# Optimization experiments

Hardware: AMD Instinct MI355X
Metric: run time of the kernel (lower is better)

## Reference

```python
import math
import jax, jax.numpy as jnp
from jax import lax

D_MODEL = 1024
BATCH = 4
SEQ = 4096
DEPTH = 2
DEC_BATCH = 128
DEC_SEQ = 1
PAST_LEN = 2048
PAGE_SIZE = 128

HEAD_DIM = 64
N_NSA_HEADS = (D_MODEL // 2) // HEAD_DIM
N_NSA_KV = N_NSA_HEADS // 4
NSA_GROUP = N_NSA_HEADS // N_NSA_KV
N_GDN_HEADS = (D_MODEL // 2) // HEAD_DIM
NSA_WIDTH = N_NSA_HEADS * HEAD_DIM
GDN_WIDTH = N_GDN_HEADS * HEAD_DIM
MIX_WIDTH = NSA_WIDTH + GDN_WIDTH
KV_WIDTH = N_NSA_KV * HEAD_DIM
GDN_QKV = 3 * GDN_WIDTH
CMP_BLOCK = 32
SLC_BLOCK = 64
TOP_N = 16
N_LOCAL = 2
WINDOW = 512
Q_BLOCK = 128
GDN_CHUNK = 64
GDN_CONV = 4
FFN_CONV = 3
D_FF = ((8 * D_MODEL // 3 + 127) // 128) * 128
PLE_DIM = 256
LN_EPS = 1e-5
RMS_EPS = 1e-6
DN_ALPHA = (2 * DEPTH) ** 0.25
DN_BETA = (8 * DEPTH) ** -0.25
NEG = -1e30

C_Q = 0
C_KV = C_Q + NSA_WIDTH
C_WIN = C_KV + 4 * KV_WIDTH
C_GATE = C_WIN + 2 * KV_WIDTH
C_GQKV = C_GATE + 3 * N_NSA_HEADS
C_GA = C_GQKV + GDN_QKV
C_GB = C_GA + N_GDN_HEADS
C_GZ = C_GB + N_GDN_HEADS
IN_WIDTH = C_GZ + GDN_WIDTH
V_COLS = ((C_KV + KV_WIDTH, C_KV + 2 * KV_WIDTH), (C_KV + 3 * KV_WIDTH, C_WIN),
          (C_WIN + KV_WIDTH, C_GATE), (C_GQKV + 2 * GDN_WIDTH, C_GA))


def alibi_slopes():
    return 2.0 ** (-8.0 * jnp.arange(1, N_NSA_HEADS + 1, dtype=jnp.float32) / N_NSA_HEADS)


def layer_norm(x, g, b):
    xf = x.astype(jnp.float32)
    mu = xf.mean(-1, keepdims=True)
    var = jnp.square(xf - mu).mean(-1, keepdims=True)
    return ((xf - mu) * lax.rsqrt(var + LN_EPS) * g.astype(jnp.float32) + b.astype(jnp.float32)).astype(x.dtype)


def causal_dwconv(x, buf, w):
    xp = jnp.concatenate([buf.astype(x.dtype), x], axis=1)
    y = lax.conv_general_dilated(xp, w[:, None, :].astype(x.dtype), window_strides=(1,), padding='VALID',
                                 dimension_numbers=('NWC', 'WIO', 'NWC'), feature_group_count=x.shape[-1])
    return y, xp[:, -(w.shape[0] - 1):]


def compress_blocks(rows, pe, phi):
    B, Lp, Hk, D = rows.shape
    blk = rows.reshape(B, Lp // CMP_BLOCK, CMP_BLOCK, Hk, D) + pe[None, None, :, None, :]
    return jnp.einsum('bnhd,de->bnhe', blk.mean(axis=2), phi)


def nsa_block(q, q_pos, kc, vc, ks_blk, vs_blk):
    B, Tq, H, D = q.shape
    Nc, Ns = kc.shape[1], ks_blk.shape[2]
    qg = q.reshape(B, Tq, N_NSA_KV, NSA_GROUP, D)
    sl = alibi_slopes().reshape(N_NSA_KV, NSA_GROUP)
    scale = D ** -0.5
    qpf = q_pos.astype(jnp.float32)
    c_end = jnp.arange(Nc) * CMP_BLOCK + (CMP_BLOCK - 1)
    c_mid = jnp.arange(Nc, dtype=jnp.float32) * CMP_BLOCK + (CMP_BLOCK - 1) / 2
    c_mask = c_end[None, :] <= q_pos[:, None]
    s = jnp.einsum('btngd,bcnd->bngtc', qg, kc).astype(jnp.float32) * scale
    s = s - sl[None, :, :, None, None] * (qpf[:, None] - c_mid[None, :])[None, None, None]
    p = jax.nn.softmax(jnp.where(c_mask, s, NEG), axis=-1) * c_mask
    o_cmp = jnp.einsum('bngtc,bcnd->btngd', p.astype(vc.dtype), vc)
    imp = p.sum(axis=2).reshape(B, N_NSA_KV, Tq, Ns, SLC_BLOCK // CMP_BLOCK).sum(-1)
    blk = jnp.arange(Ns)
    cur = q_pos // SLC_BLOCK
    future = blk[None, :] > cur[:, None]
    forced = (blk[None, :] == 0) | (((cur[:, None] - blk[None, :]) < N_LOCAL) & ~future)
    score = jnp.where(future, -jnp.inf, jnp.where(forced, jnp.inf, imp))
    k_eff = min(TOP_N, Ns)
    _, idx = lax.top_k(score, k_eff)
    b_i = jnp.arange(B)[:, None, None, None]
    h_i = jnp.arange(N_NSA_KV)[None, :, None, None]
    kg = ks_blk[b_i, h_i, idx]
    vg = vs_blk[b_i, h_i, idx]
    tok = idx[..., None] * SLC_BLOCK + jnp.arange(SLC_BLOCK)
    dist = q_pos[None, None, :, None, None] - tok
    valid = dist >= 0
    s2 = jnp.einsum('btngd,bntksd->bngtks', qg, kg).astype(jnp.float32) * scale
    s2 = s2 - sl[None, :, :, None, None, None] * dist.astype(jnp.float32)[:, :, None]
    s2 = jnp.where(valid[:, :, None], s2, NEG).reshape(B, N_NSA_KV, NSA_GROUP, Tq, k_eff * SLC_BLOCK)
    p2 = jax.nn.softmax(s2, axis=-1).reshape(B, N_NSA_KV, NSA_GROUP, Tq, k_eff, SLC_BLOCK)
    o_slc = jnp.einsum('bngtks,bntksd->btngd', p2.astype(vg.dtype), vg)
    return o_cmp.reshape(B, Tq, H, D), o_slc.reshape(B, Tq, H, D)


def window_attend(q, q_pos, k, v, k_pos):
    B, NB, Tb, H, D = q.shape
    qg = q.reshape(B, NB, Tb, N_NSA_KV, NSA_GROUP, D)
    sl = alibi_slopes().reshape(N_NSA_KV, NSA_GROUP)
    s = jnp.einsum('bjtngd,bjsnd->bjngts', qg, k).astype(jnp.float32) * (D ** -0.5)
    dist = q_pos[:, :, None] - k_pos[:, None, :]
    mask = (dist >= 0) & (dist < WINDOW) & (k_pos[:, None, :] >= 0)
    s = s - sl[None, None, :, :, None, None] * dist.astype(jnp.float32)[None, :, None, None]
    p = jax.nn.softmax(jnp.where(mask[None, :, None, None], s, NEG), axis=-1)
    o = jnp.einsum('bjngts,bjsnd->bjtngd', p.astype(v.dtype), v)
    return o.reshape(B, NB, Tb, H, D)


def gated_delta_chunked(q, k, v, g, beta, S0):
    B, T, H, D = q.shape
    C = GDN_CHUNK
    Tp = -(-T // C) * C

    def prep(a):
        a = jnp.pad(a, [(0, 0), (0, Tp - T)] + [(0, 0)] * (a.ndim - 2))
        a = a.reshape((B, Tp // C, C) + a.shape[2:])
        return jnp.moveaxis(jnp.moveaxis(a, 3, 2), 1, 0)

    q, k, v, g, beta = prep(q), prep(k), prep(v), prep(g), prep(beta)
    gc = jnp.cumsum(g, axis=-1)
    ar = jnp.arange(C)
    diff = gc[..., :, None] - gc[..., None, :]
    dec_strict = jnp.exp(jnp.where(ar[:, None] > ar[None, :], diff, -jnp.inf))
    dec_incl = jnp.exp(jnp.where(ar[:, None] >= ar[None, :], diff, -jnp.inf))
    kb = k * beta[..., None]
    A = jnp.einsum('nbhid,nbhjd->nbhij', kb, k) * dec_strict + jnp.eye(C, dtype=jnp.float32)
    rhs = jnp.concatenate([v * beta[..., None], kb * jnp.exp(gc)[..., None]], axis=-1)
    X = lax.linalg.triangular_solve(A, rhs, left_side=True, lower=True)
    val, kcd = X[..., :D], X[..., D:]
    inner = jnp.einsum('nbhid,nbhjd->nbhij', q, k) * dec_incl
    qg = q * jnp.exp(gc)[..., None]
    glast = gc[..., -1]
    kend = k * jnp.exp(glast[..., None] - gc)[..., None]

    def step(S, xs):
        val_c, kcd_c, inner_c, qg_c, kend_c, gl = xs
        vn = val_c - jnp.einsum('bhcd,bhde->bhce', kcd_c, S)
        o = jnp.einsum('bhcd,bhde->bhce', qg_c, S) + jnp.einsum('bhij,bhje->bhie', inner_c, vn)
        S = S * jnp.exp(gl)[..., None, None] + jnp.einsum('bhcd,bhce->bhde', kend_c, vn)
        return S, o

    S, o = lax.scan(step, S0, (val, kcd, inner, qg, kend, glast))
    o = jnp.moveaxis(jnp.moveaxis(o, 0, 1), 2, 3).reshape(B, Tp, H, D)[:, :T]
    return o, S


def l2norm(x):
    return x * lax.rsqrt(jnp.sum(x * x, axis=-1, keepdims=True) + RMS_EPS)


def trunk_layer(x, p, kv_past, win_buf, gdn_state, gdn_buf, ffn_buf,
                w_in, nsa_pe, nsa_phi, gdn_conv_w, gdn_A_log, gdn_dt_bias, gdn_norm_w, w_out,
                ln_g, ln_b, ffn_w_up, ffn_conv_w, ffn_w_down, ple_w_proj, ple_w_gate):
    B, T, _ = x.shape
    H, Hk, D = N_NSA_HEADS, N_NSA_KV, HEAD_DIM
    f32 = jnp.float32
    past = 0 if kv_past is None else kv_past.shape[1]
    q_pos = past + jnp.arange(T, dtype=jnp.int32)
    h = x @ w_in
    q = h[..., C_Q:C_KV].reshape(B, T, H, D)
    kv_new = h[..., C_KV:C_WIN].reshape(B, T, 4, Hk, D)
    win_new = h[..., C_WIN:C_GATE].reshape(B, T, 2, Hk, D)
    gates = jax.nn.sigmoid(h[..., C_GATE:C_GQKV]).reshape(B, T, H, 3)
    kv_all = kv_new if kv_past is None else jnp.concatenate([kv_past.astype(kv_new.dtype), kv_new], axis=1)
    L = kv_all.shape[1]
    Lp = -(-L // SLC_BLOCK) * SLC_BLOCK
    kv_all = jnp.pad(kv_all, ((0, 0), (0, Lp - L), (0, 0), (0, 0), (0, 0)))
    kc = compress_blocks(kv_all[:, :, 0], nsa_pe[0], nsa_phi[0])
    vc = compress_blocks(kv_all[:, :, 1], nsa_pe[1], nsa_phi[1])
    sel = kv_all[:, :, 2:4].reshape(B, Lp // SLC_BLOCK, SLC_BLOCK, 2, Hk, D).transpose(3, 0, 4, 1, 2, 5)
    ks_blk, vs_blk = sel[0], sel[1]
    if T > Q_BLOCK and T % Q_BLOCK == 0:
        nb = T // Q_BLOCK
        o_cmp, o_slc = lax.map(lambda a: nsa_block(a[0], a[1], kc, vc, ks_blk, vs_blk),
                               (q.reshape(B, nb, Q_BLOCK, H, D).swapaxes(0, 1), q_pos.reshape(nb, Q_BLOCK)))
        o_cmp = o_cmp.swapaxes(0, 1).reshape(B, T, H, D)
        o_slc = o_slc.swapaxes(0, 1).reshape(B, T, H, D)
    else:
        o_cmp, o_slc = nsa_block(q, q_pos, kc, vc, ks_blk, vs_blk)
    if win_buf is None:
        nb = T // Q_BLOCK
        nw = WINDOW // Q_BLOCK + 1
        wp = jnp.pad(win_new, ((0, 0), (WINDOW, 0), (0, 0), (0, 0), (0, 0))).reshape(B, nb + nw - 1, Q_BLOCK, 2, Hk, D)
        wk = jnp.stack([wp[:, i:i + nb] for i in range(nw)], axis=2).reshape(B, nb, nw * Q_BLOCK, 2, Hk, D)
        k_pos = jnp.arange(nb)[:, None] * Q_BLOCK - WINDOW + jnp.arange(nw * Q_BLOCK)[None, :]
        o_win = window_attend(q.reshape(B, nb, Q_BLOCK, H, D), q_pos.reshape(nb, Q_BLOCK),
                              wk[:, :, :, 0], wk[:, :, :, 1], k_pos)
        new_win = win_new[:, -min(WINDOW, T):]
    else:
        wb = win_buf.shape[1]
        wk = jnp.concatenate([win_buf.astype(win_new.dtype), win_new], axis=1)
        k_pos = past - wb + jnp.arange(wb + T)
        o_win = window_attend(q[:, None], q_pos[None], wk[:, None, :, 0], wk[:, None, :, 1], k_pos[None])
# ... rest of the reference not shown
```

## Files before the change

### kernel.hip

```cpp
#define PROBE_DBL 0
#include <hip/hip_runtime.h>
#include <cstdio>
#include <cstdint>
namespace pg8 {
#define PG8_LAS __attribute__((address_space(3)))
typedef unsigned short bf16_t;
typedef short bf16x8 __attribute__((ext_vector_type(8)));
typedef float f32x4 __attribute__((ext_vector_type(4)));
typedef unsigned u32x4 __attribute__((ext_vector_type(4)));
constexpr int BM = 256, BK = 64, HALF = 128, HTB = HALF * BK * 2  , STAGE_BYTES = 8 * HTB, NXCD = 8, WGM = 8;

__host__ __device__ __forceinline__ int lds_byte(int r, int c) { const int st = (r >> 4) * 2 + (c >> 5), rr = r & 15, cc = c & 31, ob = rr * 64 + cc * 2; return st * 1024 + (ob ^ (((ob >> 9) & 1) << 5)); }
__host__ __device__ __forceinline__ void stage_rc(int b, int& R, int& C) { const int st = b / 1024, sb = b % 1024, swz = sb ^ (((sb >> 9) & 1) << 5); R = (st >> 1) * 16 + swz / 64; C = (st & 1) * 32 + (swz % 64) / 2; }
__host__ __device__ __forceinline__ int perm32(int rho) { const int n = rho >> 4, i = rho & 15; return 8 * (i >> 2) + 4 * n + (i & 3); }

struct Unit { int pm, pn; };
struct Gemm { const bf16_t* A; const bf16_t* Bt; int M, N, K; };

struct StaticOrder {
    int nM, nN, nwg, G, c;
    __host__ __device__ void init(int M, int N, int G_, int c_) { nM = M / BM; nN = N / BM; nwg = nM * nN; G = G_; c = c_; }
    __host__ __device__ bool next(int i, Unit& u) const {
        const long L = (long)i * G + c; if (L >= nwg) return false;
        int wgid = (int)L; { const int q = nwg / NXCD, r = nwg % NXCD, xcd = wgid % NXCD, off = wgid / NXCD; wgid = (xcd < r ? xcd * (q + 1) : r * (q + 1) + (xcd - r) * q) + off; }
// ... 968 lines not shown
    const bf16* H = (const bf16*)(AWS + WS_H);
    const float* pe = (const float*)AIN(I_PE) + (size_t)l * 2 * 32 * 64; const float* phi = (const float*)AIN(I_PHI) + (size_t)l * 2 * 64 * 64;
    const int type = lane >> 5, d0 = (lane & 15) * 4;
    f32x4 acc = (f32x4){0.f, 0.f, 0.f, 0.f};
    u32x2 xr[32];
#pragma unroll
    for (int i = 0; i < 32; ++i) xr[i] = *(const u32x2*)(H + (size_t)(b * SEQ + cb * 32 + i) * HW + HKV + lane * 4);
#pragma unroll
    for (int i = 0; i < 32; ++i) { const f32x4 pv = *(const f32x4*)(pe + (type * 32 + i) * 64 + d0);
        acc[0] += __uint_as_float(xr[i].x << 16) + pv[0]; acc[1] += __uint_as_float(xr[i].x & 0xffff0000u) + pv[1]; acc[2] += __uint_as_float(xr[i].y << 16) + pv[2]; acc[3] += __uint_as_float(xr[i].y & 0xffff0000u) + pv[3]; }
    wave_lds_sync(); *(LAS f32x4*)(meanb + lane * 4) = acc * (1.f / 32.f); wave_lds_sync();
    float o[4];
#define PHIG(t_, d_) phi[((t_) * 64 + (d_)) * 64 + lane]
    P3_MATVEC(o, meanb, PHIG);
#undef PHIG
    bf16* KCB = (bf16*)(AWS + WS_KCB); bf16* VCB = (bf16*)(AWS + WS_VCB); const size_t ob = ((size_t)(b * 128 + cb) * 2) * 64 + lane;
    KCB[ob] = (bf16)f2bf(o[0]); KCB[ob + 64] = (bf16)f2bf(o[1]); VCB[ob] = (bf16)f2bf(o[2]); VCB[ob + 64] = (bf16)f2bf(o[3]);
}
__device__ __forceinline__ void p3_copy_chunk(const Ctx& c, int l, int kind, int chunk, int lane) {
    const bf16* H = (const bf16*)(AWS + WS_H);
    const int nun = kind == 0 ? DB * 512 : (kind == 1 ? 4 * 512 : (kind == 2 ? DB * 3 * 6 : 4 * 3 * 6));
    float* dstb = AOUT + (kind == 0 ? O_WINS + (size_t)l * DB * 512 * 256 : (kind == 1 ? O_WINP + (size_t)l * 4 * 512 * 256 : (kind == 2 ? O_GCS + (size_t)l * DB * 3 * GQKV : O_GCP + (size_t)l * 4 * 3 * GQKV)));
    const float* sw = (const float*)AIN(I_SWIN) + (size_t)l * DB * 512 * 256; const float* sgc = (const float*)AIN(I_SGCONV) + (size_t)l * DB * 3 * GQKV;
    f32x4 v[8];
#pragma unroll 1
    for (int h8 = 0; h8 < 4; ++h8) {
#pragma unroll
        for (int i = 0; i < 8; ++i) { const int u = chunk * 32 + h8 * 8 + i; v[i] = (f32x4){0.f, 0.f, 0.f, 0.f};
            if (u < nun) {
                const float* fs = nullptr; const bf16* bs = nullptr;
                if (kind == 0) { const int r = u & 511, b = u >> 9; if (r < 511) fs = sw + (size_t)(u + 1) * 256; else bs = H + (size_t)(MPR + b) * HW + HWIN; }
                else if (kind == 1) { const int r = u & 511, b = u >> 9; bs = H + (size_t)(b * SEQ + SEQ - 512 + r) * HW + HWIN; }
                else if (kind == 2) { const int seg = u % 6, row = u / 6, r = row % 3, b = row / 3; if (r < 2) fs = sgc + ((size_t)b * 3 + r + 1) * GQKV + seg * 256; else bs = H + (size_t)(MPR + b) * HW + HGQKV + seg * 256; }
                else { const int seg = u % 6, row = u / 6, r = row % 3, b = row / 3; bs = H + (size_t)(b * SEQ + SEQ - 3 + r) * HW + HGQKV + seg * 256; }
                if (fs) v[i] = *(const f32x4*)(fs + lane * 4);
                else { const u32x2 w = *(const u32x2*)(bs + lane * 4); v[i] = (f32x4){__uint_as_float(w.x << 16), __uint_as_float(w.x & 0xffff0000u), __uint_as_float(w.y << 16), __uint_as_float(w.y & 0xffff0000u)}; } } }
#pragma unroll
        for (int i = 0; i < 8; ++i) { const int u = chunk * 32 + h8 * 8 + i; if (u < nun) *(f32x4*)(dstb + (size_t)u * 256 + lane * 4) = v[i]; }
    }
}
constexpr int P3L_KC = 0, P3L_VC = 64 * 2 * 65 * 4, P3L_PHI = 2 * P3L_VC, P3L_MEAN = P3L_PHI + 32768, P3L_WV = P3L_MEAN + 8 * 1024, P3L_END = P3L_WV + 2 * 4096;
static_assert(P3L_END <= RING_BYTES, "p3 LDS");
__device__ __forceinline__ void p3_sample_seq(const Ctx& c, int l, int b) {
    LAS unsigned char* lds = c.lds; const int lane = c.lane, wid = c.wave;
    LAS float* KCl = (LAS float*)(lds + P3L_KC); LAS float* VCl = (LAS float*)(lds + P3L_VC); LAS float* PHI = (LAS float*)(lds + P3L_PHI); LAS float* meanb = (LAS float*)(lds + P3L_MEAN + wid * 1024);
    const float* pe = (const float*)AIN(I_PE) + (size_t)l * 2 * 32 * 64; const float* phi = (const float*)AIN(I_PHI) + (size_t)l * 2 * 64 * 64;
    const int* ptab = (const int*)AIN(I_PTAB); const float* cache = (const float*)AIN(I_CACHE) + (size_t)l * NPOOL * 128 * 512;
    for (int i = c.tid; i < 2048; i += 512) *(LAS f32x4*)(PHI + 4 * i) = *(const f32x4*)(phi + 4 * i);
    const int type = lane >> 5, d0 = (lane & 15) * 4;
    f32x4 pes = (f32x4){0.f, 0.f, 0.f, 0.f};
#pragma unroll 8
    for (int i = 0; i < 32; ++i) pes += *(const f32x4*)(pe + (type * 32 + i) * 64 + d0);
    __syncthreads();
#pragma unroll 1
    for (int cb = wid; cb < 64; cb += 8) {
        const int page = ptab[b * NPG + (cb >> 2)]; const float* src = cache + ((size_t)page * 128 + (cb & 3) * 32) * 512 + lane * 4;
        f32x4 acc = pes;
#pragma unroll 1
        for (int h = 0; h < 2; ++h) { f32x4 xr[16];
#pragma unroll
            for (int i = 0; i < 16; ++i) xr[i] = *(const f32x4*)(src + (size_t)(h * 16 + i) * 512);
#pragma unroll
            for (int i = 0; i < 16; ++i) acc += xr[i]; }
        wave_lds_sync(); *(LAS f32x4*)(meanb + lane * 4) = acc * (1.f / 32.f); wave_lds_sync();
        float o[4];
#define PHIL(t_, d_) PHI[((t_) * 64 + (d_)) * 64 + lane]
        P3_MATVEC(o, meanb, PHIL);
#undef PHIL
        KCl[(cb * 2 + 0) * 65 + lane] = o[0]; KCl[(cb * 2 + 1) * 65 + lane] = o[1]; VCl[(cb * 2 + 0) * 65 + lane] = o[2]; VCl[(cb * 2 + 1) * 65 + lane] = o[3];
    }
    __syncthreads();
    if (wid < 2) {
        const int n = wid, row = MPR + b; LAS float* wl = (LAS float*)(lds + P3L_WV + wid * 4096); LAS float* qbuf = wl; LAS float* pbuf = wl + 256; LAS float* impbuf = wl + 512;
        const bf16* H = (const bf16*)(AWS + WS_H);
        { f32x4 qv;
#pragma unroll
          for (int g = 0; g < 4; ++g) qv[g] = bf2f(H[(size_t)row * HW + HQ + (n * 4 + g) * 64 + lane]);
          *(LAS f32x4*)(qbuf + lane * 4) = qv; wave_lds_sync(); }
        float dot[4] = {0.f, 0.f, 0.f, 0.f}; const LAS float* kr = KCl + (lane * 2 + n) * 65;
#pragma unroll 8
        for (int d = 0; d < 64; ++d) { const float kv = kr[d]; const f32x4 q4 = *(const LAS f32x4*)(qbuf + d * 4);
#pragma unroll
            for (int g = 0; g < 4; ++g) dot[g] += kv * q4[g]; }
        const float dist = (float)PASTL - (32.f * (float)lane + 15.5f);
        f32x4 p; float imp = 0.f;
        float c8 = 0.125f; asm volatile("" : "+v"(c8));
#pragma unroll
        for (int g = 0; g < 4; ++g) { const float sv = dot[g] * c8 - exp2f(-(float)(n * 4 + g + 1)) * dist; const float mx = wave_max(sv); const float e = __expf(sv - mx); const float sum = wave_sum(e); p[g] = e / sum; imp += p[g]; }
        impbuf[lane] = imp; impbuf[64 + lane] = 0.f; *(LAS f32x4*)(pbuf + lane * 4) = p; wave_lds_sync();
        const unsigned long long mask = select_blocks(impbuf, lane, PASTL >> 6);
        float o[4] = {0.f, 0.f, 0.f, 0.f};
#pragma unroll 8
        for (int cc = 0; cc < 64; ++cc) { const float vv = VCl[(cc * 2 + n) * 65 + lane]; const f32x4 pc = *(const LAS f32x4*)(pbuf + cc * 4);
#pragma unroll
            for (int g = 0; g < 4; ++g) o[g] += pc[g] * vv; }
        if (lane == 0) ((unsigned long long*)(AWS + WS_SMASK))[b * 2 + n] = mask;
        float* oc = (float*)(AWS + WS_OCMP) + (size_t)(b * 2 + n) * 256;
#pragma unroll
        for (int g = 0; g < 4; ++g) oc[g * 64 + lane] = o[g];
    }
    __syncthreads();
}
__device__ __forceinline__ void p3_prep(const Ctx& c0, int l, int rep = 0) {
    const Ctx c = relaunder(c0);
    const int lane = c.lane;
    for (int b = c.bid; b < DB; b += c.G) p3_sample_seq(c, l, b);
    constexpr int N_A = MPR / 8, N_B = DB * 8, N_C = 4 * 128, N_D0 = DB * 512 / 32, N_D1 = 4 * 512 / 32, N_D2 = (DB * 3 * 6 + 31) / 32, N_D3 = (4 * 3 * 6 + 31) / 32;
    constexpr int E_A = N_A, E_B = E_A + N_B, E_C = E_B + N_C, E_D0 = E_C + N_D0, E_D1 = E_D0 + N_D1, E_D2 = E_D1 + N_D2, E_D3 = E_D2 + N_D3;
    unsigned* head = c.ctl + (l ? CW_P1 : CW_P0) + rep * 1024;
    LAS float* meanb = (LAS float*)(c.lds + c.wave * 4096);
    for (;;) {
        unsigned base = 0;
        if (lane == 0) base = __hip_atomic_fetch_add(head, 2u, __ATOMIC_RELAXED, __HIP_MEMORY_SCOPE_AGENT);
        base = (unsigned)__builtin_amdgcn_readfirstlane((int)base);
        if (base >= (unsigned)E_D3) break;
#pragma unroll 1
        for (int k = 0; k < 2; ++k) { const int it = (int)base + k; if (it >= E_D3) break;
            if (it < E_A) p3_gdn_rows(c, l, it, lane);
            else if (it < E_B) p3_gdn_sample(c, l, it - E_A, lane);
            else if (it < E_C) p3_cmp_prompt(c, l, it - E_B, meanb, lane);
            else if (it < E_D0) p3_copy_chunk(c, l, 0, it - E_C, lane);
            else if (it < E_D1) p3_copy_chunk(c, l, 1, it - E_D0, lane);
            else if (it < E_D2) p3_copy_chunk(c, l, 2, it - E_D1, lane);
            else p3_copy_chunk(c, l, 3, it - E_D2, lane); }
    }
}
__device__ __forceinline__ void sample_part(const Ctx& c, int l, int it, LAS float* wl, int lane) {
    const int p = it % 25, bn = it / 25, n = bn & 1, b = bn >> 1, row = MPR + b;
    LAS float* qbuf = wl; LAS float* pbuf = wl + 256;
    const bf16* H = (const bf16*)(AWS + WS_H);
    float slope[4];
#pragma unroll
    for (int g = 0; g < 4; ++g) slope[g] = exp2f(-(float)(n * 4 + g + 1));
    { f32x4 qv;
#pragma unroll
      for (int g = 0; g < 4; ++g) qv[g] = bf2f(H[(size_t)row * HW + HQ + (n * 4 + g) * 64 + lane]);
      wave_lds_sync(); *(LAS f32x4*)(qbuf + lane * 4) = qv; wave_lds_sync(); }
    OSm st; os_init(st);
    bool active = true, isb = false, valid = true; float dist = 0.f; const float* kpf = nullptr; const bf16* kpb = nullptr;
    if (p < 16) {
        const unsigned long long* mp = (const unsigned long long*)(AWS + WS_SMASK) + bn; unsigned long long mask = *mp;
        mask = ((unsigned long long)(unsigned)__builtin_amdgcn_readfirstlane((int)(unsigned)(mask >> 32)) << 32) | (unsigned)__builtin_amdgcn_readfirstlane((int)(unsigned)mask);
        for (int k = 0; k < p; ++k) mask &= mask - 1;
        if (!mask) active = false;
        else { const int j = __builtin_ctzll(mask);
            if (j < 32) { const int page = ((const int*)AIN(I_PTAB))[b * NPG + (j >> 1)]; kpf = (const float*)AIN(I_CACHE) + (size_t)l * NPOOL * 128 * 512 + ((size_t)page * 128 + (j & 1) * 64 + lane) * 512 + 256 + n * 64; dist = (float)(PASTL - (j * 64 + lane)); }
            else { isb = true; kpb = H + (size_t)row * HW + HKV + 256 + n * 64; valid = (lane == 0); } }
    } else if (p < 24) {
        const int i = 1 + (p - 16) * 64 + lane; const int ic = i > 511 ? 511 : i;
        kpf = (const float*)AIN(I_SWIN) + ((size_t)l * DB + b) * 512 * 256 + (size_t)ic * 256 + n * 64; valid = (i <= 511); dist = (float)(512 - i);
    } else { isb = true; kpb = H + (size_t)row * HW + HWIN + n * 64; valid = (lane == 0); }
    if (active) { if (isb) attend_block<bf16>(st, kpb, kpb + 128, valid, dist, qbuf, pbuf, lane, slope); else attend_block<float>(st, kpf, kpf + 128, valid, dist, qbuf, pbuf, lane, slope); }
    float* pt = (float*)(AWS + WS_PART) + (size_t)it * 264;
    if (lane == 0) { *(f32x4*)pt = (f32x4){st.m[0], st.m[1], st.m[2], st.m[3]}; *(f32x4*)(pt + 4) = (f32x4){st.l[0], st.l[1], st.l[2], st.l[3]}; }
#pragma unroll
    for (int g = 0; g < 4; ++g) pt[8 + g * 64 + lane] = st.o[g];
}
__device__ __forceinline__ void sample_combine(const Ctx& c, int l, int bn, int lane) {
    const int n = bn & 1, b = bn >> 1, row = MPR + b;
    const float* pt = (const float*)(AWS + WS_PART) + (size_t)bn * 25 * 264; const float* HS = (const float*)(AWS + WS_HS); const float* oc = (const float*)(AWS + WS_OCMP) + (size_t)bn * 256;
    float res[2][4];
#pragma unroll
    for (int br = 0; br < 2; ++br) { const int p0 = br ? 16 : 0, np = br ? 9 : 16;
        float M[4] = {NEGV, NEGV, NEGV, NEGV};
#pragma unroll 4
        for (int k = 0; k < np; ++k) { const f32x4 mv = *(const f32x4*)(pt + (size_t)(p0 + k) * 264);
#pragma unroll
            for (int g = 0; g < 4; ++g) M[g] = fmaxf(M[g], mv[g]); }
        float L[4] = {0.f, 0.f, 0.f, 0.f}, O[4] = {0.f, 0.f, 0.f, 0.f};
#pragma unroll 4
        for (int k = 0; k < np; ++k) { const float* pp = pt + (size_t)(p0 + k) * 264; const f32x4 mv = *(const f32x4*)pp, lv = *(const f32x4*)(pp + 4);
#pragma unroll
            for (int g = 0; g < 4; ++g) { const float f = __expf(mv[g] - M[g]); L[g] += lv[g] * f; O[g] += pp[8 + g * 64 + lane] * f; } }
#pragma unroll
        for (int g = 0; g < 4; ++g) res[br][g] = L[g] > 0.f ? O[g] / L[g] : 0.f; }
    bf16* MIX = (bf16*)(AWS + WS_MIX);
#pragma unroll
    for (int g = 0; g < 4; ++g) { const int hq = n * 4 + g; const float* gp = HS + (size_t)row * 64 + hq * 3;
        MIX[(size_t)row * DM + hq * 64 + lane] = (bf16)f2bf(sigmoidf_(gp[0]) * oc[g * 64 + lane] + sigmoidf_(gp[1]) * res[0][g] + sigmoidf_(gp[2]) * res[1][g]); }
}
__device__ __forceinline__ void p4_mixers(const Ctx& c0, int l, int rep = 0) {
    const Ctx c = relaunder(c0);
    LAS float* wl = (LAS float*)(c.lds + c.wave * 4096);
    const int lane = c.lane;
    if (!(rep && (AIN_DBL & 32))) {
        if (c.bid < 64 && c.wave < 4) { const int ci = c.bid * 4 + c.wave; gdn_chain8(c, l, ci >> 6, (ci >> 3) & 7, ci & 7, (LAS float*)(c.lds + 32768 + c.wave * 20480), lane); }
        else if (c.bid >= 64) {
            unsigned* head = c.ctl + (l ? CW_Q1 : CW_Q0) + rep * 1024;
            constexpr int N_GS = DB * 8, N_NS = DB * 2 * 25, N_ALL = N_GS + N_NS;
            for (;;) {
                unsigned it = 0;
                if (lane == 0) it = __hip_atomic_fetch_add(head, 1u, __ATOMIC_RELAXED, __HIP_MEMORY_SCOPE_AGENT);
                it = (unsigned)__builtin_amdgcn_readfirstlane((int)it);
                if (it >= (unsigned)N_ALL) break;
                if (it < (unsigned)N_NS) sample_part(c, l, (int)it, wl, lane);
                else { const int k = (int)it - N_NS; gdn_item_sample(c, l, k >> 3, k & 7, wl, lane); }
            }
        }
        __syncthreads();
    }
    {
        volatile LAS unsigned* slot = (volatile LAS unsigned*)(c.lds - CTLB + MISC_OFF + 64);
        for (;;) {
            if (c.wave == 0 && hw_lane() == 0) { unsigned* head = c.ctl + (l ? CW_U1 : CW_U0) + rep * 1024; *slot = __hip_atomic_fetch_add(head, 1u, __ATOMIC_RELAXED, __HIP_MEMORY_SCOPE_AGENT); }
            __syncthreads();
            const unsigned u = *slot;
            __syncthreads();
            if (u >= 512u) break;
            nsa_unit(c, l, (int)(u >> 1) & 3, (int)u & 1, 63 - (int)(u >> 3));
        }
    }
}

__device__ __forceinline__ void p_ln(const Ctx& c0, int l, int which, bool final_out) {
    const Ctx c = relaunder(c0);
    const int gw = c.bid * 8 + c.wave, NGW = c.G * 8, lane = c.lane;
    const float* T1 = (const float*)(AWS + WS_T1); float* XF = (float*)(AWS + WS_XF); bf16* XB = (bf16*)(AWS + WS_XB);
    const float* g = (const float*)AIN(I_LNG) + (size_t)(l * 3 + which) * DM; const float* bb = (const float*)AIN(I_LNB) + (size_t)(l * 3 + which) * DM;
    f32x4 gv[4], bv[4];
#pragma unroll
    for (int j = 0; j < 4; ++j) { gv[j] = *(const f32x4*)(g + lane * 4 + 256 * j); bv[j] = *(const f32x4*)(bb + lane * 4 + 256 * j); }
    f32x4 nx[4];
    if (gw < MTOT) {
#pragma unroll
        for (int j = 0; j < 4; ++j) nx[j] = *(const f32x4*)(T1 + (size_t)gw * DM + lane * 4 + 256 * j); }
    for (int m = gw; m < MTOT; m += NGW) {
        f32x4 v[4]; float s = 0.f;
#pragma unroll
        for (int j = 0; j < 4; ++j) { v[j] = nx[j]; s += (v[j][0] + v[j][1]) + (v[j][2] + v[j][3]); }
        if (m + NGW < MTOT) {
#pragma unroll
            for (int j = 0; j < 4; ++j) nx[j] = *(const f32x4*)(T1 + (size_t)(m + NGW) * DM + lane * 4 + 256 * j); }
        const float mean = wave_sum_fast(s) * (1.f / DM); float s2 = 0.f;
#pragma unroll
        for (int j = 0; j < 4; ++j) { v[j] = v[j] - mean; s2 += (v[j][0] * v[j][0] + v[j][1] * v[j][1]) + (v[j][2] * v[j][2] + v[j][3] * v[j][3]); }
        const float rstd = rsqrtf(wave_sum_fast(s2) * (1.f / DM) + LN_EPS);
        float* of = final_out ? (m < MPR ? AOUT + O_YP + (size_t)m * DM : AOUT + O_YS + (size_t)(m - MPR) * DM) : XF + (size_t)m * DM;
#pragma unroll
        for (int j = 0; j < 4; ++j) { const f32x4 y = v[j] * rstd * gv[j] + bv[j]; *(f32x4*)(of + lane * 4 + 256 * j) = y;
            if (!final_out) { u32x2 w; w.x = pk2(y[0], y[1]); w.y = pk2(y[2], y[3]); *(u32x2*)(XB + (size_t)m * DM + lane * 4 + 256 * j) = w; } }
    }
}

__device__ __forceinline__ float gelu_as(float v) {
    const float av = fabsf(v), t = __builtin_amdgcn_rcpf(av * 0.2316418882f + 1.0f);
    float q = t * 0.5307027145f + (-0.7265760135f); q = q * t + 0.7107068705f; q = q * t + (-0.142248368f); q = q * t + 0.127414796f; q = q * t;
    const float e = __builtin_amdgcn_exp2f((v * v) * (-0.72134752044f));
    const float m = v * (q * e);
    return v < 0.f ? m : v - m;
}
__device__ __forceinline__ float gelu_erf(float x) { return 0.5f * x * (1.0f + erff(x * 0.70710678118654752f)); }
__device__ __forceinline__ void p8_act(const Ctx& c0, int l) {
    const Ctx c = relaunder(c0);
    const int lane = c.lane, gw = c.bid * 8 + c.wave, NGW = c.G * 8;
    const bf16* UP = (const bf16*)(AWS + WS_UP); bf16* ACT = (bf16*)(AWS + WS_ACT);
    const float* fw = (const float*)AIN(I_FCW) + (size_t)l * 3 * DFF; const float* sfc = (const float*)AIN(I_SFCONV) + (size_t)l * DB * 2 * DFF;
    constexpr int NCG = DFF / 8, NCW = (NCG + 63) / 64, NRB = MPR / 16;
    for (int it = gw; it < NRB * NCW; it += NGW) {
        const int rb = it / NCW, cgi = (it % NCW) * 64 + lane; const bool on = cgi < NCG; const int cc = (on ? cgi : 0) * 8;
        const int m0 = rb * 16; const bool first = (m0 & (SEQ - 1)) == 0;
        float w0[8], w1[8], w2[8];
#pragma unroll
        for (int h = 0; h < 2; ++h) { const f32x4 a = *(const f32x4*)(fw + cc + 4 * h), b = *(const f32x4*)(fw + DFF + cc + 4 * h), d = *(const f32x4*)(fw + 2 * DFF + cc + 4 * h);
#pragma unroll
            for (int q = 0; q < 4; ++q) { w0[4 * h + q] = a[q]; w1[4 * h + q] = b[q]; w2[4 * h + q] = d[q]; } }
        float x2[8], x1[8];
        { u32x4 h2 = (u32x4){0u, 0u, 0u, 0u}, h1 = (u32x4){0u, 0u, 0u, 0u};
          if (!first) { h2 = *(const u32x4*)(UP + (size_t)(m0 - 2) * UPW + cc); h1 = *(const u32x4*)(UP + (size_t)(m0 - 1) * UPW + cc); }
          unpack8(h2, x2); unpack8(h1, x1); }
#pragma unroll 1
        for (int r8 = 0; r8 < 2; ++r8) {
            u32x4 ur[8], mr[8];
#pragma unroll
            for (int r = 0; r < 8; ++r) { ur[r] = *(const u32x4*)(UP + (size_t)(m0 + r8 * 8 + r) * UPW + cc); mr[r] = *(const u32x4*)(UP + (size_t)(m0 + r8 * 8 + r) * UPW + DFF + cc); }
#pragma unroll
            for (int r = 0; r < 8; ++r) { float x0[8], mu[8]; unpack8(ur[r], x0); unpack8(mr[r], mu);
                float y[8];
#pragma unroll
                for (int q = 0; q < 8; ++q) y[q] = gelu_as(w0[q] * x2[q] + w1[q] * x1[q] + w2[q] * x0[q]) * mu[q];
                u32x4 o; o.x = pk2(y[0], y[1]); o.y = pk2(y[2], y[3]); o.z = pk2(y[4], y[5]); o.w = pk2(y[6], y[7]);
                if (on) *(u32x4*)(ACT + (size_t)(m0 + r8 * 8 + r) * DFF + cc) = o;
#pragma unroll
                for (int q = 0; q < 8; ++q) { x2[q] = x1[q]; x1[q] = x0[q]; } }
        }
    }
    const size_t gt = (size_t)c.bid * 512 + c.tid, GT = (size_t)c.G * 512;
    constexpr int CPR = DFF / 4;
    for (size_t i = gt; i < (size_t)DB * CPR; i += GT) { const int b = (int)(i / CPR), cc = (int)(i % CPR) * 4, m = MPR + b;
        const u32x2 u0 = *(const u32x2*)(UP + (size_t)m * UPW + cc); const u32x2 um = *(const u32x2*)(UP + (size_t)m * UPW + DFF + cc);
        const float x0[4] = {__uint_as_float(u0.x << 16), __uint_as_float(u0.x & 0xffff0000u), __uint_as_float(u0.y << 16), __uint_as_float(u0.y & 0xffff0000u)};
        const float mu[4] = {__uint_as_float(um.x << 16), __uint_as_float(um.x & 0xffff0000u), __uint_as_float(um.y << 16), __uint_as_float(um.y & 0xffff0000u)};
        const f32x4 s0 = *(const f32x4*)(sfc + ((size_t)b * 2 + 0) * DFF + cc), s1 = *(const f32x4*)(sfc + ((size_t)b * 2 + 1) * DFF + cc);
        const f32x4 w0 = *(const f32x4*)(fw + cc), w1 = *(const f32x4*)(fw + DFF + cc), w2 = *(const f32x4*)(fw + 2 * DFF + cc);
        float r[4];
#pragma unroll
        for (int j = 0; j < 4; ++j) r[j] = gelu_as(w0[j] * s0[j] + w1[j] * s1[j] + w2[j] * x0[j]) * mu[j];
        u32x2 w; w.x = pk2(r[0], r[1]); w.y = pk2(r[2], r[3]); *(u32x2*)(ACT + (size_t)m * DFF + cc) = w; }
    { float* o = AOUT + O_FCP + (size_t)l * 4 * 2 * DFF;
      for (size_t i = gt; i < (size_t)4 * 2 * DFF; i += GT) { const int cc = (int)(i % DFF), r = (int)(i / DFF) & 1, b = (int)(i / (2 * DFF)); o[i] = bf2f(UP[(size_t)(b * SEQ + SEQ - 2 + r) * UPW + cc]); } }
    { float* o = AOUT + O_FCS + (size_t)l * DB * 2 * DFF;
      for (size_t i = gt; i < (size_t)DB * 2 * DFF; i += GT) { const int cc = (int)(i % DFF), r = (int)(i / DFF) & 1, b = (int)(i / (2 * DFF)); o[i] = (r == 0) ? sfc[i + DFF] : bf2f(UP[(size_t)(MPR + b) * UPW + cc]); } }
}

constexpr int NPH = 2 + 2 * 12;
__global__ void __launch_bounds__(512, 2) fwd_kernel(Args a) {
    extern __shared__ __attribute__((aligned(16))) unsigned char lds_raw[];
    Ctx c; c.lds = (LAS unsigned char*)lds_raw + CTLB; LAS unsigned char* lctl = (LAS unsigned char*)lds_raw; c.tid = threadIdx.x; c.lane = c.tid & 63; c.wave = __builtin_amdgcn_readfirstlane(c.tid >> 6); c.bid = blockIdx.x; c.G = gridDim.x;
    volatile LAS unsigned* MISC = (volatile LAS unsigned*)(lctl + MISC_OFF);
    if (c.tid < CTLB / 4) ((LAS unsigned*)lctl)[c.tid] = 0u;
    __syncthreads();
    { const unsigned* ap = (const unsigned*)&a; LAS unsigned* la = (LAS unsigned*)(lctl + ARGS_OFF); if (c.tid < 58) la[c.tid] = ap[c.tid]; c.la = la; }
    __syncthreads();
    c.ctl = (unsigned*)(AWS + WS_CTL);
    XcdBarrier bar; bar.bar = c.ctl + CW_BAR; bar.x = 0; bar.st = nullptr; bar.w0 = (c.wave == 0);
    const int lo = a.ph_lo, hi = a.ph_hi, dbl = a.dbl;
    if (hi - lo > 1 || dbl) { bar = xcd_barrier_post(c.ctl + CW_BAR, MISC + 8); bar.w0 = (c.wave == 0); }
#define GEMM_CALL(...) do { for (int rp = 0; rp <= ((dbl >> 4) & 1); ++rp) { if (rp) xcd_barrier(bar); __VA_ARGS__; } } while (0)
#define IN(k) (lo <= (k) && (k) < hi)
#define SEAM(k) do { if (IN(k) && IN((k) + 1)) xcd_barrier(bar); } while (0)
    const Ctx cb = c;
    LAS unsigned char* ring = cb.lds;
    if (IN(0)) { p0_prologue(cb); } SEAM(0);
    if (IN(1)) {
        const Ctx c = relaunder(cb);
        for (int l = 0; l < 2; ++l) {
            pg8::Gemm g{(const pg8::bf16_t*)(AWS + WS_PB) + (size_t)l * MPAD * PLED, (const pg8::bf16_t*)(AWS + WS_WPJ) + (size_t)l * DM * PLED, MPAD, DM, PLED};
            pg8::StaticOrder S; S.init(MPAD, DM, c.G, c.bid); pg8::EpiF32 E{(float*)(AWS + WS_PP) + (size_t)l * MPAD * DM, DM};
            pg8::gemm_phase<pg8::EpiF32, pg8::StaticOrder, false, false>(ring, g, S, E, c.wave); }
    } SEAM(1);
    for (int l = 0; l < 2; ++l) {
        const int p = 2 + l * 12;
        const Ctx c = relaunder(cb);
        if (IN(p + 0)) {
            pg8::Gemm g{(const pg8::bf16_t*)(AWS + WS_XB), (const pg8::bf16_t*)(AWS + WS_WIN) + (size_t)l * HW * DM, MPAD, HW, DM};
            pg8::StaticOrder S; S.init(MPAD, HW, c.G, c.bid);
            pg8::EpiIn E{(pg8::bf16_t*)(AWS + WS_H), (float*)(AWS + WS_HS), AOUT + O_KVP + (size_t)l * MPR * 512, AOUT + O_KVS + (size_t)l * DB * 512};
            GEMM_CALL(pg8::gemm_phase<pg8::EpiIn, pg8::StaticOrder, false, false>(ring, g, S, E, c.wave));
        } SEAM(p + 0);
        if (IN(p + 1)) { for (int rp = 0; rp <= (dbl & 1); ++rp) { if (rp) xcd_barrier(bar); p3_prep(c, l, rp); } } SEAM(p + 1);
        if (IN(p + 2)) { for (int rp = 0; rp <= ((dbl >> 1) & 1); ++rp) { if (rp) xcd_barrier(bar); p4_mixers(c, l, rp); } } SEAM(p + 2);
        if (IN(p + 3)) { p4b_gdn_norm(c, l); } SEAM(p + 3);
        if (IN(p + 4)) {
            pg8::Gemm g{(const pg8::bf16_t*)(AWS + WS_MIX), (const pg8::bf16_t*)(AWS + WS_WOUT) + (size_t)l * DM * DM, MPAD, DM, DM};
            pg8::StaticOrder S; S.init(MPAD, DM, c.G, c.bid); pg8::EpiRes E{(const float*)(AWS + WS_XF), (float*)(AWS + WS_T1)};
            GEMM_CALL(pg8::gemm_phase<pg8::EpiRes, pg8::StaticOrder, false, false>(ring, g, S, E, c.wave));
        } SEAM(p + 4);
        if (IN(p + 5)) { for (int rp = 0; rp <= ((dbl >> 2) & 1); ++rp) { if (rp) xcd_barrier(bar); p_ln(c, l, 0, false); } } SEAM(p + 5);
        if (IN(p + 6)) {
            pg8::Gemm g{(const pg8::bf16_t*)(AWS + WS_XB), (const pg8::bf16_t*)(AWS + WS_WUP) + (size_t)l * UPW * DM, MPAD, UPW, DM};
            pg8::StaticOrder S; S.init(MPAD, UPW, c.G, c.bid); pg8::EpiBf16<0> E{(pg8::bf16_t*)(AWS + WS_UP), UPW, nullptr, 0, 0, 1.f};
            GEMM_CALL(pg8::gemm_phase<pg8::EpiBf16<0>, pg8::StaticOrder, false, false>(ring, g, S, E, c.wave));
        } SEAM(p + 6);
        if (IN(p + 7)) { for (int rp = 0; rp <= ((dbl >> 3) & 1); ++rp) { if (rp) xcd_barrier(bar); p8_act(c, l); } } SEAM(p + 7);
        if (IN(p + 8)) {
            pg8::Gemm g{(const pg8::bf16_t*)(AWS + WS_ACT), (const pg8::bf16_t*)(AWS + WS_WDN) + (size_t)l * DM * DFF, MPAD, DM, DFF};
            pg8::StaticOrder S; S.init(MPAD, DM, c.G, c.bid); pg8::EpiRes E{(const float*)(AWS + WS_XF), (float*)(AWS + WS_T1)};
            GEMM_CALL(pg8::gemm_phase<pg8::EpiRes, pg8::StaticOrder, false, false>(ring, g, S, E, c.wave));
        } SEAM(p + 8);
        if (IN(p + 9)) { p_ln(c, l, 1, false); } SEAM(p + 9);
        if (IN(p + 10)) {
            pg8::Gemm g{(const pg8::bf16_t*)(AWS + WS_XB), (const pg8::bf16_t*)(AWS + WS_WGT) + (size_t)l * DM * DM, MPAD, DM, DM};
            pg8::StaticOrder S; S.init(MPAD, DM, c.G, c.bid); pg8::EpiGate E{(const float*)(AWS + WS_XF), (const float*)(AWS + WS_PP) + (size_t)l * MPAD * DM, (float*)(AWS + WS_T1)};
            GEMM_CALL(pg8::gemm_phase<pg8::EpiGate, pg8::StaticOrder, false, false>(ring, g, S, E, c.wave));
        } SEAM(p + 10);
        if (IN(p + 11)) { p_ln(c, l, 2, l == 1); } SEAM(p + 11);
    }
#undef IN
#undef SEAM
}

extern "C" void kernel_launch(void* const* d_in, const int* in_sizes, int n_in, void* d_out, int out_size, void* d_ws, size_t ws_size, hipStream_t stream) {
    static int grid = 0;
    if (grid == 0) {
        if (n_in != 25 || (size_t)out_size != O_END || ws_size < WS_END) { fprintf(stderr, "kernel_launch: unexpected shapes (n_in %d out %d ws %zu)\n", n_in, out_size, ws_size); grid = -1; return; }
        int dev = 0, cus = 0;
        if (hipGetDevice(&dev) != hipSuccess || hipDeviceGetAttribute(&cus, hipDeviceAttributeMultiprocessorCount, dev) != hipSuccess) { grid = -1; return; }
        if (hipFuncSetAttribute((const void*)fwd_kernel, hipFuncAttributeMaxDynamicSharedMemorySize, LDS_BYTES) != hipSuccess) { fprintf(stderr, "kernel_launch: hipFuncSetAttribute failed\n"); grid = -1; return; }
        int per_cu = 0; (void)hipOccupancyMaxActiveBlocksPerMultiprocessor(&per_cu, (const void*)fwd_kernel, 512, LDS_BYTES); (void)hipGetLastError();
        grid = cus;
    }
    if (grid < 0) return;
    (void)hipMemsetAsync((char*)d_ws + WS_CTL, 0, CTL_BYTES, stream);
    Args a{};
    for (int i = 0; i < 25; ++i) a.in[i] = d_in[i];
    a.out = (float*)d_out; a.ws = (unsigned char*)d_ws;
#if MK_MULTI
    for (int p = 0; p < NPH; ++p) { a.ph_lo = p; a.ph_hi = p + 1; hipLaunchKernelGGL(fwd_kernel, dim3(grid), dim3(512), LDS_BYTES, stream, a); }
#else
    a.ph_lo = 0; a.ph_hi = NPH; a.dbl = PROBE_DBL; hipLaunchKernelGGL(fwd_kernel, dim3(grid), dim3(512), LDS_BYTES, stream, a);
#endif
}
```

Before: 3.473 ms.

## Split decode rows into a dedicated split-K small GEMM for all projections

Every projection GEMM now covers only the prompt rows (MPR) with the large 256-row tiles. The 128 decode rows are handled by a new gemm_small routine that splits K across the 8 waves with 32x32 MFMA, reduces the partial sums in LDS, and applies matching epilogues. This removes the padded 256-row tile that was mostly wasted on the 128 decode rows. The trade-offs are extra LDS reduction traffic and barriers, and the small items are placed on the blocks that get the least large-tile work, counting down from the last block.

```diff
diff --git a/kernel.hip b/kernel.hip
--- a/kernel.hip
+++ b/kernel.hip
@@ -1294,6 +1294,60 @@
       for (size_t i = gt; i < (size_t)DB * 2 * DFF; i += GT) { const int cc = (int)(i % DFF), r = (int)(i / DFF) & 1, b = (int)(i / (2 * DFF)); o[i] = (r == 0) ? sfc[i + DFF] : bf2f(UP[(size_t)(MPR + b) * UPW + cc]); } }
 }
 
+
+typedef short bf16x8s __attribute__((ext_vector_type(8)));
+typedef float f32x16s __attribute__((ext_vector_type(16)));
+template <class Epi>
+__device__ __forceinline__ void gemm_small(const Ctx& c, const bf16* A, const bf16* Bt, int K, int nitems, const Epi& E) {
+    LAS float* red = (LAS float*)c.lds; const int lane = hw_lane()  , wid = c.wave, r32 = lane & 31, hi = lane >> 5;
+    const int kw = K >> 3, nst = kw >> 4;
+    for (int it = c.G - 1 - c.bid; it < nitems; it += c.G) {
+        const int n0 = it * 32;
+        f32x16s acc[4];
+#pragma unroll
+        for (int rb = 0; rb < 4; ++rb)
+#pragma unroll
+            for (int r = 0; r < 16; ++r) acc[rb][r] = 0.f;
+        const bf16* ap = A + (size_t)r32 * K + wid * kw + 8 * hi; const bf16* bp = Bt + (size_t)(n0 + r32) * K + wid * kw + 8 * hi;
+#pragma unroll 1
+        for (int ks = 0; ks < nst; ks += 2) {
+            bf16x8s af[2][4], bf[2];
+#pragma unroll
+            for (int u = 0; u < 2; ++u) { bf[u] = *(const bf16x8s*)(bp + (ks + u) * 16);
+#pragma unroll
+                for (int rb = 0; rb < 4; ++rb) af[u][rb] = *(const bf16x8s*)(ap + (size_t)rb * 32 * K + (ks + u) * 16); }
+#pragma unroll
+            for (int u = 0; u < 2; ++u)
+#pragma unroll
+                for (int rb = 0; rb < 4; ++rb) acc[rb] = __builtin_amdgcn_mfma_f32_32x32x16_bf16(af[u][rb], bf[u], acc[rb], 0, 0, 0);
+        }
+#pragma unroll
+        for (int rb = 0; rb < 4; ++rb)
+#pragma unroll
+            for (int r = 0; r < 16; ++r) red[(size_t)(wid * 64 + rb * 16 + r) * 64 + lane] = acc[rb][r];
+        __syncthreads();
+#pragma unroll
+        for (int q = 0; q < 8; ++q) { const int rr = wid * 8 + q, rb = rr >> 4, r = rr & 15; float v = 0.f;
+#pragma unroll
+            for (int w = 0; w < 8; ++w) v += red[(size_t)(w * 64 + rr) * 64 + lane];
+            E(rb * 32 + (r & 3) + 8 * (r >> 2) + 4 * hi, n0 + r32, v); }
+        __syncthreads();
+    }
+}
+struct SEpiIn { bf16* H; float* HS; float* kvs;
+    __device__ __forceinline__ void operator()(int r, int col, float v) const { const int row = MPR + r;
+        H[(size_t)row * HW + col] = (bf16)f2bf(v);
+        if (col >= HKV && col < HWIN) kvs[(size_t)r * 512 + (col - HKV)] = v;
+        if (col >= HSM && col < HSM + 64) HS[(size_t)row * 64 + (col - HSM)] = v; } };
+struct SEpiRes { const float* XF; float* T1;
+    __device__ __forceinline__ void operator()(int r, int col, float v) const { const size_t o = (size_t)(MPR + r) * DM + col; T1[o] = XF[o] * DN_ALPHA + v; } };
+struct SEpiGate { const float* XF; const float* PP; float* T1;
+    __device__ __forceinline__ void operator()(int r, int col, float v) const { const size_t o = (size_t)(MPR + r) * DM + col; T1[o] = XF[o] * DN_ALPHA + PP[o] / (1.0f + __expf(-v)); } };
+struct SEpiBf { bf16* O; int ldc;
+    __device__ __forceinline__ void operator()(int r, int col, float v) const { O[(size_t)(MPR + r) * ldc + col] = (bf16)f2bf(v); } };
+struct SEpiF { float* O; int ldc;
+    __device__ __forceinline__ void operator()(int r, int col, float v) const { O[(size_t)(MPR + r) * ldc + col] = v; } };
+
 constexpr int NPH = 2 + 2 * 12;
 __global__ void __launch_bounds__(512, 2) fwd_kernel(Args a) {
     extern __shared__ __attribute__((aligned(16))) unsigned char lds_raw[];
@@ -1316,44 +1370,50 @@
     if (IN(1)) {
         const Ctx c = relaunder(cb);
         for (int l = 0; l < 2; ++l) {
-            pg8::Gemm g{(const pg8::bf16_t*)(AWS + WS_PB) + (size_t)l * MPAD * PLED, (const pg8::bf16_t*)(AWS + WS_WPJ) + (size_t)l * DM * PLED, MPAD, DM, PLED};
-            pg8::StaticOrder S; S.init(MPAD, DM, c.G, c.bid); pg8::EpiF32 E{(float*)(AWS + WS_PP) + (size_t)l * MPAD * DM, DM};
-            pg8::gemm_phase<pg8::EpiF32, pg8::StaticOrder, false, false>(ring, g, S, E, c.wave); }
+            pg8::Gemm g{(const pg8::bf16_t*)(AWS + WS_PB) + (size_t)l * MPAD * PLED, (const pg8::bf16_t*)(AWS + WS_WPJ) + (size_t)l * DM * PLED, MPR, DM, PLED};
+            pg8::StaticOrder S; S.init(MPR, DM, c.G, c.bid); pg8::EpiF32 E{(float*)(AWS + WS_PP) + (size_t)l * MPAD * DM, DM};
+            pg8::gemm_phase<pg8::EpiF32, pg8::StaticOrder, false, false>(ring, g, S, E, c.wave);
+            gemm_small(c, (const bf16*)(AWS + WS_PB) + ((size_t)l * MPAD + MPR) * PLED, (const bf16*)(AWS + WS_WPJ) + (size_t)l * DM * PLED, PLED, DM / 32, SEpiF{(float*)(AWS + WS_PP) + (size_t)l * MPAD * DM, DM}); }
     } SEAM(1);
     for (int l = 0; l < 2; ++l) {
         const int p = 2 + l * 12;
         const Ctx c = relaunder(cb);
         if (IN(p + 0)) {
-            pg8::Gemm g{(const pg8::bf16_t*)(AWS + WS_XB), (const pg8::bf16_t*)(AWS + WS_WIN) + (size_t)l * HW * DM, MPAD, HW, DM};
-            pg8::StaticOrder S; S.init(MPAD, HW, c.G, c.bid);
+            pg8::Gemm g{(const pg8::bf16_t*)(AWS + WS_XB), (const pg8::bf16_t*)(AWS + WS_WIN) + (size_t)l * HW * DM, MPR, HW, DM};
+            pg8::StaticOrder S; S.init(MPR, HW, c.G, c.bid);
             pg8::EpiIn E{(pg8::bf16_t*)(AWS + WS_H), (float*)(AWS + WS_HS), AOUT + O_KVP + (size_t)l * MPR * 512, AOUT + O_KVS + (size_t)l * DB * 512};
             GEMM_CALL(pg8::gemm_phase<pg8::EpiIn, pg8::StaticOrder, false, false>(ring, g, S, E, c.wave));
+            gemm_small(c, (const bf16*)(AWS + WS_XB) + (size_t)MPR * DM, (const bf16*)(AWS + WS_WIN) + (size_t)l * HW * DM, DM, HW / 32, SEpiIn{(bf16*)(AWS + WS_H), (float*)(AWS + WS_HS), AOUT + O_KVS + (size_t)l * DB * 512});
         } SEAM(p + 0);
         if (IN(p + 1)) { for (int rp = 0; rp <= (dbl & 1); ++rp) { if (rp) xcd_barrier(bar); p3_prep(c, l, rp); } } SEAM(p + 1);
         if (IN(p + 2)) { for (int rp = 0; rp <= ((dbl >> 1) & 1); ++rp) { if (rp) xcd_barrier(bar); p4_mixers(c, l, rp); } } SEAM(p + 2);
         if (IN(p + 3)) { p4b_gdn_norm(c, l); } SEAM(p + 3);
         if (IN(p + 4)) {
-            pg8::Gemm g{(const pg8::bf16_t*)(AWS + WS_MIX), (const pg8::bf16_t*)(AWS + WS_WOUT) + (size_t)l * DM * DM, MPAD, DM, DM};
-            pg8::StaticOrder S; S.init(MPAD, DM, c.G, c.bid); pg8::EpiRes E{(const float*)(AWS + WS_XF), (float*)(AWS + WS_T1)};
+            pg8::Gemm g{(const pg8::bf16_t*)(AWS + WS_MIX), (const pg8::bf16_t*)(AWS + WS_WOUT) + (size_t)l * DM * DM, MPR, DM, DM};
+            pg8::StaticOrder S; S.init(MPR, DM, c.G, c.bid); pg8::EpiRes E{(const float*)(AWS + WS_XF), (float*)(AWS + WS_T1)};
             GEMM_CALL(pg8::gemm_phase<pg8::EpiRes, pg8::StaticOrder, false, false>(ring, g, S, E, c.wave));
+            gemm_small(c, (const bf16*)(AWS + WS_MIX) + (size_t)MPR * DM, (const bf16*)(AWS + WS_WOUT) + (size_t)l * DM * DM, DM, DM / 32, SEpiRes{(const float*)(AWS + WS_XF), (float*)(AWS + WS_T1)});
         } SEAM(p + 4);
         if (IN(p + 5)) { for (int rp = 0; rp <= ((dbl >> 2) & 1); ++rp) { if (rp) xcd_barrier(bar); p_ln(c, l, 0, false); } } SEAM(p + 5);
         if (IN(p + 6)) {
-            pg8::Gemm g{(const pg8::bf16_t*)(AWS + WS_XB), (const pg8::bf16_t*)(AWS + WS_WUP) + (size_t)l * UPW * DM, MPAD, UPW, DM};
-            pg8::StaticOrder S; S.init(MPAD, UPW, c.G, c.bid); pg8::EpiBf16<0> E{(pg8::bf16_t*)(AWS + WS_UP), UPW, nullptr, 0, 0, 1.f};
+            pg8::Gemm g{(const pg8::bf16_t*)(AWS + WS_XB), (const pg8::bf16_t*)(AWS + WS_WUP) + (size_t)l * UPW * DM, MPR, UPW, DM};
+            pg8::StaticOrder S; S.init(MPR, UPW, c.G, c.bid); pg8::EpiBf16<0> E{(pg8::bf16_t*)(AWS + WS_UP), UPW, nullptr, 0, 0, 1.f};
             GEMM_CALL(pg8::gemm_phase<pg8::EpiBf16<0>, pg8::StaticOrder, false, false>(ring, g, S, E, c.wave));
+            gemm_small(c, (const bf16*)(AWS + WS_XB) + (size_t)MPR * DM, (const bf16*)(AWS + WS_WUP) + (size_t)l * UPW * DM, DM, UPW / 32, SEpiBf{(bf16*)(AWS + WS_UP), UPW});
         } SEAM(p + 6);
         if (IN(p + 7)) { for (int rp = 0; rp <= ((dbl >> 3) & 1); ++rp) { if (rp) xcd_barrier(bar); p8_act(c, l); } } SEAM(p + 7);
         if (IN(p + 8)) {
-            pg8::Gemm g{(const pg8::bf16_t*)(AWS + WS_ACT), (const pg8::bf16_t*)(AWS + WS_WDN) + (size_t)l * DM * DFF, MPAD, DM, DFF};
-            pg8::StaticOrder S; S.init(MPAD, DM, c.G, c.bid); pg8::EpiRes E{(const float*)(AWS + WS_XF), (float*)(AWS + WS_T1)};
+            pg8::Gemm g{(const pg8::bf16_t*)(AWS + WS_ACT), (const pg8::bf16_t*)(AWS + WS_WDN) + (size_t)l * DM * DFF, MPR, DM, DFF};
+            pg8::StaticOrder S; S.init(MPR, DM, c.G, c.bid); pg8::EpiRes E{(const float*)(AWS + WS_XF), (float*)(AWS + WS_T1)};
             GEMM_CALL(pg8::gemm_phase<pg8::EpiRes, pg8::StaticOrder, false, false>(ring, g, S, E, c.wave));
+            gemm_small(c, (const bf16*)(AWS + WS_ACT) + (size_t)MPR * DFF, (const bf16*)(AWS + WS_WDN) + (size_t)l * DM * DFF, DFF, DM / 32, SEpiRes{(const float*)(AWS + WS_XF), (float*)(AWS + WS_T1)});
         } SEAM(p + 8);
         if (IN(p + 9)) { p_ln(c, l, 1, false); } SEAM(p + 9);
         if (IN(p + 10)) {
-            pg8::Gemm g{(const pg8::bf16_t*)(AWS + WS_XB), (const pg8::bf16_t*)(AWS + WS_WGT) + (size_t)l * DM * DM, MPAD, DM, DM};
-            pg8::StaticOrder S; S.init(MPAD, DM, c.G, c.bid); pg8::EpiGate E{(const float*)(AWS + WS_XF), (const float*)(AWS + WS_PP) + (size_t)l * MPAD * DM, (float*)(AWS + WS_T1)};
+            pg8::Gemm g{(const pg8::bf16_t*)(AWS + WS_XB), (const pg8::bf16_t*)(AWS + WS_WGT) + (size_t)l * DM * DM, MPR, DM, DM};
+            pg8::StaticOrder S; S.init(MPR, DM, c.G, c.bid); pg8::EpiGate E{(const float*)(AWS + WS_XF), (const float*)(AWS + WS_PP) + (size_t)l * MPAD * DM, (float*)(AWS + WS_T1)};
             GEMM_CALL(pg8::gemm_phase<pg8::EpiGate, pg8::StaticOrder, false, false>(ring, g, S, E, c.wave));
+            gemm_small(c, (const bf16*)(AWS + WS_XB) + (size_t)MPR * DM, (const bf16*)(AWS + WS_WGT) + (size_t)l * DM * DM, DM, DM / 32, SEpiGate{(const float*)(AWS + WS_XF), (const float*)(AWS + WS_PP) + (size_t)l * MPAD * DM, (float*)(AWS + WS_T1)});
         } SEAM(p + 10);
         if (IN(p + 11)) { p_ln(c, l, 2, l == 1); } SEAM(p + 11);
     }
```

After: 3.314 ms. -4.6%, faster.
